# Performance work log

Hardware: AMD Instinct MI355X
Metric: run time of the kernel (lower is better)

Reference implementation:

```python
"""Hybrid chunk-causal streaming-encoder block (Hymba-style parallel head groups).

One trunk layer (DEPTH = 1), over all SEQ positions at once:
  mod  = SiLU(c) @ W_ada + b_ada -> adaLN (shift, scale, gate) for the mixer and the FFN sub-layer
  h    = RMSNorm(x) * (1 + scale) + shift
  P    = h @ W_in  (single combined input projection; columns partitioned as
         [conv B | conv C | conv h | MLA q-latent | MLA kv-latent | MLA rotary key])
  conv group : B * causal_depthwise_conv3(C * h_conv)           (D_MODEL/2 channels, 8 groups)
  MLA group  : multi-head latent attention, low-rank q and kv, decoupled rotary key,
               block-causal chunk mask (CHUNK = 64), swept in 128-query blocks
  x    = x + gate * W_out(concat(groupRMS(conv), groupRMS(MLA)))
  h2   = RMSNorm(x) * (1 + scale2) + shift2
  x    = x + gate2 * PEER(h2)   (product-key retrieval over 128^2 single-neuron experts)
  y    = RMSNorm(x)

Inputs: x (BATCH, SEQ, D_MODEL) f32, c (BATCH, D_MODEL) f32, per-layer weights with leading DEPTH axis.
Output: (BATCH, SEQ, D_MODEL).
"""
import jax, jax.numpy as jnp
from jax import lax
import numpy as np

D_MODEL = 2048
BATCH = 4
SEQ = 2048
DEPTH = 1

CHUNK = 64
Q_BLOCK = 128
D_CONV = D_MODEL // 2
CONV_GROUPS = 8
CONV_K = 3
QK_NOPE = 128
QK_ROPE = 64
V_HEAD = 128
MLA_HEADS = (D_MODEL // 2) // V_HEAD
D_ATTN_OUT = MLA_HEADS * V_HEAD
Q_LORA = D_MODEL // 4
KV_LORA = D_MODEL // 4
ROPE_THETA = 10000.0
D_MIX = D_CONV + D_ATTN_OUT
IN_SPLIT_SIZES = (D_CONV, D_CONV, D_CONV, Q_LORA, KV_LORA, QK_ROPE)
IN_COLS = sum(IN_SPLIT_SIZES)
PEER_HEADS = 8
PEER_N_KEYS = 128
PEER_N_EXPERTS = PEER_N_KEYS * PEER_N_KEYS
PEER_QDIM = 256
PEER_TOPK = 16
PEER_TOKEN_BLOCK = 128
N_MOD = 6
EPS = 1e-6
NEG_INF = -1e30


def rms_norm(x, g):
    x32 = x.astype(jnp.float32)
    y = x32 * lax.rsqrt(jnp.mean(x32 * x32, axis=-1, keepdims=True) + EPS)
    return (y * g.astype(jnp.float32)).astype(x.dtype)


def group_rms_norm(x, g, n_groups):
    shp = x.shape
    xg = x.reshape(shp[:-1] + (n_groups, shp[-1] // n_groups)).astype(jnp.float32)
    y = xg * lax.rsqrt(jnp.mean(xg * xg, axis=-1, keepdims=True) + EPS)
    return (y.reshape(shp) * g.astype(jnp.float32)).astype(x.dtype)


def rope_tables(seq, dim):
    inv = 1.0 / (ROPE_THETA ** (jnp.arange(0, dim, 2, dtype=jnp.float32) / dim))
    ang = jnp.arange(seq, dtype=jnp.float32)[:, None] * inv[None, :]
    return jnp.cos(ang), jnp.sin(ang)


def apply_rope(x, cos, sin):
    x32 = x.astype(jnp.float32)
    x1, x2 = jnp.split(x32, 2, axis=-1)
    out = jnp.concatenate([x1 * cos - x2 * sin, x2 * cos + x1 * sin], axis=-1)
    return out.astype(x.dtype)


def short_conv_mixer(b_gate, c_gate, h, conv_w):
    z = c_gate * h
    seq = z.shape[1]
    zp = jnp.pad(z, ((0, 0), (CONV_K - 1, 0), (0, 0)))
    y = conv_w[0] * zp[:, 0:seq]
    for k in range(1, CONV_K):
        y = y + conv_w[k] * zp[:, k:k + seq]
    return b_gate * y


def mla_attention(q_lat, kv_lat, k_rope_raw, g_q_lat, w_uq, g_kv_lat, w_ukv):
    bsz, seq, _ = q_lat.shape
    q = (rms_norm(q_lat, g_q_lat) @ w_uq).reshape(bsz, seq, MLA_HEADS, QK_NOPE + QK_ROPE)
    q_nope, q_rope = q[..., :QK_NOPE], q[..., QK_NOPE:]
    kv = (rms_norm(kv_lat, g_kv_lat) @ w_ukv).reshape(bsz, seq, MLA_HEADS, QK_NOPE + V_HEAD)
    k_nope, v = kv[..., :QK_NOPE], kv[..., QK_NOPE:]
    cos, sin = rope_tables(seq, QK_ROPE)
    q_rope = apply_rope(q_rope, cos[None, :, None, :], sin[None, :, None, :])
    k_rope = apply_rope(k_rope_raw, cos[None], sin[None])
    scale = (QK_NOPE + QK_ROPE) ** -0.5
    chunk_id = jnp.arange(seq) // CHUNK
    outs = []
    for blk in range(seq // Q_BLOCK):
        q0, q1 = blk * Q_BLOCK, (blk + 1) * Q_BLOCK
        s = (jnp.einsum('bqhd,bkhd->bhqk', q_nope[:, q0:q1], k_nope[:, :q1])
             + jnp.einsum('bqhr,bkr->bhqk', q_rope[:, q0:q1], k_rope[:, :q1])).astype(jnp.float32) * scale
        mask = chunk_id[None, :q1] <= chunk_id[q0:q1, None]
        s = jnp.where(mask, s, NEG_INF)
        p = jax.nn.softmax(s, axis=-1).astype(v.dtype)
        outs.append(jnp.einsum('bhqk,bkhd->bqhd', p, v[:, :q1]))
    o = jnp.concatenate(outs, axis=1)
    return o.reshape(bsz, seq, D_ATTN_OUT)


def peer_ffn(h, w_q, sub_keys, u_tab, v_tab):
    bsz, seq, d = h.shape
    q = (h @ w_q).reshape(bsz, seq, PEER_HEADS, 2, PEER_QDIM // 2)
    scores = jnp.einsum('bshpd,hpnd->bshpn', q, sub_keys).astype(jnp.float32)
    top_v, top_i = lax.top_k(scores, PEER_TOPK)
    cand = top_v[..., 0, :, None] + top_v[..., 1, None, :]
    cand = cand.reshape(bsz, seq, PEER_HEADS, PEER_TOPK * PEER_TOPK)
    best_v, best_i = lax.top_k(cand, PEER_TOPK)
    i1 = jnp.take_along_axis(top_i[..., 0, :], best_i // PEER_TOPK, axis=-1)
    i2 = jnp.take_along_axis(top_i[..., 1, :], best_i % PEER_TOPK, axis=-1)
    expert = i1 * PEER_N_KEYS + i2
    gate = jax.nn.softmax(best_v, axis=-1).astype(h.dtype)
    n_sel = PEER_HEADS * PEER_TOPK
    n_blk = (bsz * seq) // PEER_TOKEN_BLOCK
    hb = h.reshape(n_blk, PEER_TOKEN_BLOCK, d)
    eb = expert.reshape(n_blk, PEER_TOKEN_BLOCK, n_sel)
    gb = gate.reshape(n_blk, PEER_TOKEN_BLOCK, n_sel)

    def token_block(args):
        hx, ids, g = args
        u = u_tab[ids]
        a = jnp.einsum('td,tnd->tn', hx, u)
        act = jax.nn.gelu(a, approximate=False) * g
        return jnp.einsum('tn,tnd->td', act, v_tab[ids])

    out = lax.map(token_block, (hb, eb, gb))
    return out.reshape(bsz, seq, d)


def setup_inputs(seed: int = 0) -> dict:
    key = jax.random.key(seed)
    ks = jax.random.split(key, 20)
    f32 = jnp.float32
    nrm = lambda k, shape, s: jax.random.normal(k, shape, f32) * s
    gain = lambda k, shape: 1.0 + 0.02 * jax.random.normal(k, shape, f32)
    L = DEPTH
    return {
        'x': jax.random.normal(ks[0], (BATCH, SEQ, D_MODEL), f32),
        'c': jax.random.normal(ks[1], (BATCH, D_MODEL), f32),
        'w_ada': nrm(ks[2], (L, D_MODEL, N_MOD * D_MODEL), 0.5 * D_MODEL ** -0.5),
        'b_ada': nrm(ks[3], (L, N_MOD * D_MODEL), 0.02),
        'g_norm_mix': gain(ks[4], (L, D_MODEL)),
        'w_in': nrm(ks[5], (L, D_MODEL, IN_COLS), D_MODEL ** -0.5),
        'conv_w': nrm(ks[6], (L, CONV_K, D_CONV), CONV_K ** -0.5),
        'g_q_lat': gain(ks[7], (L, Q_LORA)),
        'w_uq': nrm(ks[8], (L, Q_LORA, MLA_HEADS * (QK_NOPE + QK_ROPE)), Q_LORA ** -0.5),
        'g_kv_lat': gain(ks[9], (L, KV_LORA)),
        'w_ukv': nrm(ks[10], (L, KV_LORA, MLA_HEADS * (QK_NOPE + V_HEAD)), KV_LORA ** -0.5),
        'g_out_conv': gain(ks[11], (L, D_CONV)),
        'g_out_attn': gain(ks[12], (L, D_ATTN_OUT)),
        'w_out': nrm(ks[13], (L, D_MIX, D_MODEL), D_MIX ** -0.5),
        'g_norm_ffn': gain(ks[14], (L, D_MODEL)),
        'peer_w_q': nrm(ks[15], (L, D_MODEL, PEER_HEADS * PEER_QDIM), D_MODEL ** -0.5),
        'peer_sub_keys': nrm(ks[16], (L, PEER_HEADS, 2, PEER_N_KEYS, PEER_QDIM // 2), (PEER_QDIM // 2) ** -0.5),
        'peer_u': nrm(ks[17], (L, PEER_N_EXPERTS, D_MODEL), D_MODEL ** -0.5),
        'peer_v': nrm(ks[18], (L, PEER_N_EXPERTS, D_MODEL), PEER_HEADS ** -0.5),
        'g_final': gain(ks[19], (D_MODEL,)),
    }


def reference(x, c, w_ada, b_ada, g_norm_mix, w_in, conv_w, g_q_lat, w_uq, g_kv_lat, w_ukv,
              g_out_conv, g_out_attn, w_out, g_norm_ffn, peer_w_q, peer_sub_keys, peer_u, peer_v, g_final):
    split_at = np.cumsum(IN_SPLIT_SIZES)[:-1].tolist()
    c_act = jax.nn.silu(c)
    for l in range(DEPTH):
        mod = c_act @ w_ada[l] + b_ada[l]
        sh_m, sc_m, gt_m, sh_f, sc_f, gt_f = [m[:, None, :] for m in jnp.split(mod, N_MOD, axis=-1)]
        h = rms_norm(x, g_norm_mix[l]) * (1 + sc_m) + sh_m
        proj = h @ w_in[l]
        b_g, c_g, h_c, q_lat, kv_lat, k_rope_raw = jnp.split(proj, split_at, axis=-1)
        conv_out = short_conv_mixer(b_g, c_g, h_c, conv_w[l])
        attn_out = mla_attention(q_lat, kv_lat, k_rope_raw, g_q_lat[l], w_uq[l],
                                 g_kv_lat[l], w_ukv[l])
        merged = jnp.concatenate([group_rms_norm(conv_out, g_out_conv[l], CONV_GROUPS),
                                  group_rms_norm(attn_out, g_out_attn[l], MLA_HEADS)], axis=-1)
        x = x + gt_m * (merged @ w_out[l])
        h2 = rms_norm(x, g_norm_ffn[l]) * (1 + sc_f) + sh_f
        x = x + gt_f * peer_ffn(h2, peer_w_q[l], peer_sub_keys[l], peer_u[l], peer_v[l])
    return rms_norm(x, g_final)
```

## Files before the change

kernel.hip:

```cpp
#include <hip/hip_runtime.h>
#include <cstdio>
#include <cstdint>

#ifndef N_LAUNCH_PER_PHASE
#define N_LAUNCH_PER_PHASE 0
#endif

#define DI __device__ __forceinline__
typedef unsigned short u16;
typedef __attribute__((ext_vector_type(8))) short bf16x8;
typedef __attribute__((ext_vector_type(16))) float f32x16;
typedef __attribute__((ext_vector_type(2))) __bf16 bf2_t;
typedef __attribute__((ext_vector_type(2))) float f2_t;
typedef __attribute__((ext_vector_type(4))) unsigned u32x4;
typedef __attribute__((ext_vector_type(2))) unsigned u32x2;
typedef __attribute__((ext_vector_type(4))) float f32x4v;
DI float4 nt_load4(const float* p) { const f32x4v t = __builtin_nontemporal_load((const f32x4v*)p); return make_float4(t[0], t[1], t[2], t[3]); }
DI void nt_store4(void* p, unsigned a, unsigned b, unsigned c, unsigned d) { const u32x4 t = {a, b, c, d}; __builtin_nontemporal_store(t, (u32x4*)p); }
#define MFMA(a, b, c) __builtin_amdgcn_mfma_f32_32x32x16_bf16((a), (b), (c), 0, 0, 0)

constexpr int T_ = 8192, D_ = 2048, S_ = 2048;
constexpr int INC = 4160;
constexpr float EPS = 1e-6f;
constexpr int NPH = 13;

constexpr size_t al256(size_t x) { return (x + 255) & ~(size_t)255; }
constexpr size_t WS_BAR = 0;
constexpr size_t WS_MOD = 32768;
constexpr size_t WS_ROPE = WS_MOD + al256(4 * 12288 * 4);
constexpr size_t WS_WINT = WS_ROPE + al256(2048 * 32 * 8);
constexpr size_t WS_WUQT = WS_WINT + al256((size_t)4224 * 2048 * 2);
constexpr size_t WS_WUKVT = WS_WUQT + al256((size_t)1536 * 512 * 2);
constexpr size_t WS_WOUTT = WS_WUKVT + al256((size_t)2048 * 512 * 2);
constexpr size_t WS_WQT = WS_WOUTT + al256((size_t)2048 * 2048 * 2);
constexpr size_t WS_SK = WS_WQT + al256((size_t)2048 * 2048 * 2);
constexpr size_t WS_U = WS_SK + al256((size_t)262144 * 2);
constexpr size_t WS_V = WS_U + al256((size_t)16384 * 2048);
constexpr size_t WS_H = WS_V + al256((size_t)16384 * 2048);
constexpr size_t WS_P = WS_H + al256((size_t)T_ * D_ * 2);
constexpr size_t WS_Q = WS_P + al256((size_t)T_ * INC * 2);
constexpr size_t WS_K = WS_Q + al256((size_t)T_ * 1536 * 2);
constexpr size_t WS_VT = WS_K + al256((size_t)T_ * 1536 * 2);
constexpr size_t WS_MG = WS_VT + al256((size_t)T_ * 1024 * 2);
constexpr size_t WS_X1 = WS_MG + al256((size_t)T_ * D_ * 2);
constexpr size_t WS_IDS = WS_X1 + al256((size_t)T_ * D_ * 4);
constexpr size_t WS_GATE = WS_IDS + al256((size_t)T_ * 128 * 4);
constexpr size_t WS_USC = WS_GATE + al256((size_t)T_ * 128 * 4);
constexpr size_t WS_VSC = WS_USC + 65536;
constexpr size_t WS_MODP = WS_VSC + 65536;
constexpr size_t WS_ACT = WS_MODP + al256((size_t)4 * 4 * 12288 * 4);
constexpr size_t WS_H2Q = WS_ACT + al256((size_t)T_ * 128 * 4);
constexpr size_t WS_HSC = WS_H2Q + al256((size_t)T_ * D_);
constexpr size_t WS_SSQ = WS_HSC + al256((size_t)T_ * 4);
constexpr size_t WS_END = WS_SSQ + al256((size_t)T_ * 16 * 4);
constexpr size_t WS_PA = WS_MG;
constexpr size_t WS_OUTP = WS_Q;
static_assert(WS_VT + (size_t)T_ * 1024 * 2 - WS_Q >= (size_t)T_ * D_ * 4, "OUTP alias");
static_assert((size_t)8 * T_ * 128 * 4 <= (size_t)T_ * D_ * 2, "PA alias");

constexpr int LDS_BYTES = 16 + 2 * 2 * 128 * 72 * 2 + 512;

struct Params {
  const float* in[20];
  float* out;
  char* ws;
  int ph_lo, ph_hi, coop, pad;
};

DI unsigned pk2(float a, float b) { f2_t v = {a, b}; bf2_t r = __builtin_convertvector(v, bf2_t); return __builtin_bit_cast(unsigned, r); }
DI float bflo(unsigned u) { return __uint_as_float(u << 16); }
DI float bfhi(unsigned u) { return __uint_as_float(u & 0xffff0000u); }
DI float dot2(unsigned a, unsigned b, float c) { return __builtin_amdgcn_fdot2_f32_bf16(__builtin_bit_cast(bf2_t, a), __builtin_bit_cast(bf2_t, b), c, false); }
DI float wave_sum(float v) {
#pragma unroll
  for (int o = 32; o >= 1; o >>= 1) v += __shfl_xor(v, o);
  return v;
}

#define XB_TMO      128
#define XB_XCNT(j)  (256  + 64 * (j))
#define XB_XSUB(j)  (1280 + 64 * (j))
#define XB_XGEN(j)  (2304 + 64 * (j))
#define XB_TOP      3328
#define XB_TOPGEN   3392
#define XCD_BAR_WORDS 3456
#define XB_SPIN_CAP (1u << 22)
#define LAS __attribute__((address_space(3)))
DI unsigned xb_ld(unsigned* p) { return __hip_atomic_load(p, __ATOMIC_RELAXED, __HIP_MEMORY_SCOPE_AGENT); }
DI unsigned xb_add(unsigned* p, unsigned v) { return __hip_atomic_fetch_add(p, v, __ATOMIC_RELAXED, __HIP_MEMORY_SCOPE_AGENT); }
DI unsigned xb_xcc_id() { return (unsigned)__builtin_amdgcn_s_getreg((3 << 11) | 20) & 0xFu; }
#define XB_SPIN(cond, bar) do { unsigned _sp = 0; while (cond) { __builtin_amdgcn_s_sleep(1); \
    if ((++_sp & 255u) == 0u) { if (xb_ld(&(bar)[XB_TMO])) break; if (_sp > XB_SPIN_CAP) { atomicAdd(&(bar)[XB_TMO], 1u); break; } } } } while (0)
struct XcdBarrier { unsigned* bar; unsigned x; volatile LAS unsigned* st; };
DI XcdBarrier xcd_barrier_post(unsigned* bar, volatile LAS unsigned* st) {
  XcdBarrier b; b.bar = bar; b.x = xb_xcc_id(); b.st = st;
  if (threadIdx.x == 0) (void)xb_add(&bar[XB_XCNT(b.x)], 1u);
  return b;
}
DI void xcd_barrier_complete(unsigned* bar, unsigned x, unsigned& nloc, unsigned& nx) {
  const unsigned G = gridDim.x * gridDim.y * gridDim.z;
  unsigned sum, cnt, mine, sp = 0u;
  for (;;) {
    sum = 0u; cnt = 0u; mine = 0u;
#pragma unroll
    for (unsigned j = 0; j < 16; ++j) { const unsigned c = xb_ld(&bar[XB_XCNT(j)]); sum += c; cnt += (c > 0u) ? 1u : 0u; mine = (j == x) ? c : mine; }
    if (sum == G) break;
    __builtin_amdgcn_s_sleep(1);
    if ((++sp & 255u) == 0u) { if (xb_ld(&bar[XB_TMO])) break; if (sp > XB_SPIN_CAP) { atomicAdd(&bar[XB_TMO], 1u); break; } }
  }
  nloc = mine > 0u ? mine : 1u; nx = cnt > 0u ? cnt : 1u;
}
DI void xcd_barrier(const XcdBarrier& b) {
  asm volatile("s_waitcnt vmcnt(0)" ::: "memory");
  __syncthreads();
  if (threadIdx.x == 0) {
    unsigned* bar = b.bar;
    __builtin_amdgcn_s_waitcnt(0);
    unsigned nloc = b.st[0], nx = b.st[1];
    if (nloc == 0u) { xcd_barrier_complete(bar, b.x, nloc, nx); b.st[0] = nloc; b.st[1] = nx; }
    const unsigned old = xb_add(&bar[XB_XSUB(b.x)], 1u);
    const unsigned gen = old / nloc;
    if (old + 1u == (gen + 1u) * nloc) {
      __builtin_amdgcn_fence(__ATOMIC_RELEASE, "agent");
      asm volatile("s_waitcnt vmcnt(0)" ::: "memory");
      const unsigned og = xb_add(&bar[XB_TOP], 1u);
      const unsigned tg = og / nx;
      if (og + 1u == (tg + 1u) * nx) xb_add(&bar[XB_TOPGEN], 1u);
      else XB_SPIN(xb_ld(&bar[XB_TOPGEN]) == tg, bar);
      __builtin_amdgcn_fence(__ATOMIC_ACQUIRE, "agent");
      xb_add(&bar[XB_XGEN(b.x)], 1u);
      asm volatile("s_waitcnt vmcnt(0)" ::: "memory");
    } else {
      XB_SPIN(xb_ld(&bar[XB_XGEN(b.x)]) == gen, bar);
      __builtin_amdgcn_fence(__ATOMIC_ACQUIRE, "agent");
      asm volatile("s_waitcnt vmcnt(0)" ::: "memory");
    }
  }
  __syncthreads();
}

template <bool SWAP, class Epi>
DI void gemm_tile(const u16* __restrict__ A, int lda, const u16* __restrict__ Bt, int ldb, int K, int m0, int n0, char* smem, Epi&& epi) {
  u16* As = (u16*)(smem + 16);
  u16* Bs = As + 2 * 128 * 72;
  const int tid = threadIdx.x, lane = tid & 63, w = tid >> 6, wm = w >> 1, wn = w & 1;
  const int r = lane & 31, hi = lane >> 5;
  f32x16 acc[2][2];
#pragma unroll
  for (int a = 0; a < 2; ++a)
#pragma unroll
    for (int b = 0; b < 2; ++b)
#pragma unroll
      for (int i = 0; i < 16; ++i) acc[a][b][i] = 0.f;
  const int srow = tid >> 3, skc = tid & 7;
  const u16* ag = A + (size_t)(m0 + srow) * lda + skc * 8;
  const u16* bg = Bt + (size_t)(n0 + srow) * ldb + skc * 8;
  u32x4 ra[4], rb[4];
#pragma unroll
  for (int i = 0; i < 4; ++i) { ra[i] = *(const u32x4*)(ag + (size_t)i * 32 * lda); rb[i] = *(const u32x4*)(bg + (size_t)i * 32 * ldb); }
  __syncthreads();
#pragma unroll
  for (int i = 0; i < 4; ++i) { *(u32x4*)(As + (srow + 32 * i) * 72 + skc * 8) = ra[i]; *(u32x4*)(Bs + (srow + 32 * i) * 72 + skc * 8) = rb[i]; }
  __syncthreads();
  const int KT = K >> 6;
  for (int kt = 0; kt < KT; ++kt) {
    const int buf = kt & 1;
    if (kt + 1 < KT) {
      const int k0 = (kt + 1) << 6;
#pragma unroll
      for (int i = 0; i < 4; ++i) { ra[i] = *(const u32x4*)(ag + (size_t)i * 32 * lda + k0); rb[i] = *(const u32x4*)(bg + (size_t)i * 32 * ldb + k0); }
    }
    const u16* Asb = As + buf * 128 * 72 + (wm * 64 + r) * 72 + hi * 8;
    const u16* Bsb = Bs + buf * 128 * 72 + (wn * 64 + r) * 72 + hi * 8;
#pragma unroll
    for (int ks = 0; ks < 4; ++ks) {
      bf16x8 af[2], bfr[2];
      af[0] = *(const bf16x8*)(Asb + ks * 16);
      af[1] = *(const bf16x8*)(Asb + 32 * 72 + ks * 16);
      bfr[0] = *(const bf16x8*)(Bsb + ks * 16);
      bfr[1] = *(const bf16x8*)(Bsb + 32 * 72 + ks * 16);
#pragma unroll
      for (int mi = 0; mi < 2; ++mi)
#pragma unroll
        for (int ni = 0; ni < 2; ++ni) {
          if (SWAP) acc[mi][ni] = MFMA(bfr[ni], af[mi], acc[mi][ni]);
          else acc[mi][ni] = MFMA(af[mi], bfr[ni], acc[mi][ni]);
        }
    }
    if (kt + 1 < KT) {
      const int nb = buf ^ 1;
#pragma unroll
      for (int i = 0; i < 4; ++i) { *(u32x4*)(As + nb * 128 * 72 + (srow + 32 * i) * 72 + skc * 8) = ra[i]; *(u32x4*)(Bs + nb * 128 * 72 + (srow + 32 * i) * 72 + skc * 8) = rb[i]; }
    }
    __syncthreads();
  }
  epi(acc, m0 + wm * 64, n0 + wn * 64, r, hi);
}

DI void tile_rstd512(const u16* __restrict__ A, int lda, int m0, float* rs) {
  const int tid = threadIdx.x, row = tid >> 1, half = tid & 1;
  const uint4* p = (const uint4*)(A + (size_t)(m0 + row) * lda + half * 256);
  float ss = 0.f;
#pragma unroll 8
  for (int i = 0; i < 32; ++i) {
    uint4 v = p[i];
    ss = dot2(v.x, v.x, ss); ss = dot2(v.y, v.y, ss); ss = dot2(v.z, v.z, ss); ss = dot2(v.w, v.w, ss);
  }
  ss += __shfl_xor(ss, 1);
  if (half == 0) rs[row] = rsqrtf(ss * (1.f / 512.f) + EPS);
}

DI void transpose_item(const float* __restrict__ src, int N, int K, const float* __restrict__ scale, u16* __restrict__ dst, int tk, int tn, char* smem) {
  float* tile = (float*)(smem + 16);
  const int t = threadIdx.x;
  __syncthreads();
  {
    const int rr = t >> 4, c4 = (t & 15) * 4;
#pragma unroll
    for (int ps = 0; ps < 4; ++ps) {
      const int kk = ps * 16 + rr, k = tk * 64 + kk;
      float4 v = nt_load4(src + (size_t)k * N + tn * 64 + c4);
      const float sc = scale ? scale[k] : 1.f;
      tile[kk * 65 + c4 + 0] = v.x * sc; tile[kk * 65 + c4 + 1] = v.y * sc; tile[kk * 65 + c4 + 2] = v.z * sc; tile[kk * 65 + c4 + 3] = v.w * sc;
    }
  }
  __syncthreads();
  {
    const int n = t & 63, kc = (t >> 6) * 16;
    unsigned o[8];
#pragma unroll
    for (int j = 0; j < 8; ++j) o[j] = pk2(tile[(kc + 2 * j) * 65 + n], tile[(kc + 2 * j + 1) * 65 + n]);
    uint4* d = (uint4*)(dst + (size_t)(tn * 64 + n) * K + tk * 64 + kc);
    d[0] = make_uint4(o[0], o[1], o[2], o[3]); d[1] = make_uint4(o[4], o[5], o[6], o[7]);
  }
}

DI void convert_item(const float* __restrict__ src, u16* __restrict__ dst, size_t base) {
  const int t = threadIdx.x;
#pragma unroll
  for (int st = 0; st < 4; ++st) {
    const size_t idx = base + st * 2048 + t * 8;
    float4 a = *(const float4*)(src + idx), b = *(const float4*)(src + idx + 4);
    *(uint4*)(dst + idx) = make_uint4(pk2(a.x, a.y), pk2(a.z, a.w), pk2(b.x, b.y), pk2(b.z, b.w));
  }
}

DI float wave_max(float v) {
#pragma unroll
  for (int o = 32; o >= 1; o >>= 1) v = fmaxf(v, __shfl_xor(v, o));
  return v;
}
DI void fp8_rows_item(const float* __restrict__ src, unsigned char* __restrict__ dst, float* __restrict__ scales, int item) {
  const int lane = threadIdx.x & 63, w = threadIdx.x >> 6;
  const int row = item * 4 + w;
  const float* sr = src + (size_t)row * 2048 + lane * 16;
  float4 v[8];
  float amax = 0.f;
#pragma unroll
  for (int j = 0; j < 2; ++j)
#pragma unroll
    for (int q = 0; q < 4; ++q) {
      const float4 t = nt_load4(sr + 1024 * j + q * 4);
      v[j * 4 + q] = t;
      amax = fmaxf(amax, fmaxf(fmaxf(fabsf(t.x), fabsf(t.y)), fmaxf(fabsf(t.z), fabsf(t.w))));
    }
  amax = wave_max(amax);
  int e = 0;
  if (amax > 0.f) e = (int)floorf(log2f(384.f / amax));
  e = e < -100 ? -100 : (e > 100 ? 100 : e);
  const float sc = ldexpf(1.f, e);
  if (lane == 0) scales[row] = ldexpf(1.f, -e);
#pragma unroll
  for (int j = 0; j < 2; ++j) {
    unsigned d[4];
#pragma unroll
    for (int q = 0; q < 4; ++q) {
      const float4 t = v[j * 4 + q];
      unsigned pk = __builtin_amdgcn_cvt_pk_fp8_f32(t.x * sc, t.y * sc, 0, false);
      pk = __builtin_amdgcn_cvt_pk_fp8_f32(t.z * sc, t.w * sc, pk, true);
      d[q] = pk;
    }
    nt_store4(dst + (size_t)row * 2048 + 1024 * j + lane * 16, d[0], d[1], d[2], d[3]);
  }
}

DI unsigned pack_i8x4(float a, float b, float c, float d) {
  const int ia = __float2int_rn(a), ib = __float2int_rn(b), ic = __float2int_rn(c), id = __float2int_rn(d);
  return (unsigned)(ia & 0xff) | ((unsigned)(ib & 0xff) << 8) | ((unsigned)(ic & 0xff) << 16) | ((unsigned)id << 24);
}
DI void i8_rows_item(const float* __restrict__ src, unsigned char* __restrict__ dst, float* __restrict__ scales, int item) {
  const int lane = threadIdx.x & 63, w = threadIdx.x >> 6;
  const int row = item * 4 + w;
  const float* sr = src + (size_t)row * 2048 + lane * 16;
  float4 v[8];
  float amax = 0.f;
#pragma unroll
  for (int j = 0; j < 2; ++j)
#pragma unroll
    for (int q = 0; q < 4; ++q) {
      const float4 t = nt_load4(sr + 1024 * j + q * 4);
      v[j * 4 + q] = t;
      amax = fmaxf(amax, fmaxf(fmaxf(fabsf(t.x), fabsf(t.y)), fmaxf(fabsf(t.z), fabsf(t.w))));
    }
  amax = wave_max(amax);
  const float sc = amax > 0.f ? 127.f / amax : 0.f;
  if (lane == 0) scales[row] = amax * (1.f / 127.f);
#pragma unroll
  for (int j = 0; j < 2; ++j) {
    unsigned d[4];
#pragma unroll
    for (int q = 0; q < 4; ++q) { const float4 t = v[j * 4 + q]; d[q] = pack_i8x4(t.x * sc, t.y * sc, t.z * sc, t.w * sc); }
    nt_store4(dst + (size_t)row * 2048 + 1024 * j + lane * 16, d[0], d[1], d[2], d[3]);
  }
}

DI void mod_item(const Params& p, int item, char* smem) {
  float* cact = (float*)(smem + 16);
  float* red = cact + 4 * 512;
  const int t = threadIdx.x;
  const int cgi = item % 192, ksp = item / 192, kbase = ksp * 512;
  const float* c = p.in[1]; const float* W = p.in[2];
  float* mod = (float*)(p.ws + WS_MODP);
  __syncthreads();
  for (int i = t; i < 4 * 512; i += 256) { float v = c[(i >> 9) * 2048 + kbase + (i & 511)]; cact[i] = v / (1.f + __expf(-v)); }
  __syncthreads();
  const int cq = t & 15, kl = t >> 4, c0 = cgi * 64;
  float acc[4][4];
#pragma unroll
  for (int b = 0; b < 4; ++b)
#pragma unroll
    for (int j = 0; j < 4; ++j) acc[b][j] = 0.f;
  const float* wp = W + (size_t)(kbase + kl) * 12288 + c0 + cq * 4;
#pragma unroll 8
  for (int i = 0; i < 32; ++i) {
    const int k = kl + 16 * i;
    float4 w4 = nt_load4(wp + (size_t)i * 16 * 12288);
#pragma unroll
    for (int b = 0; b < 4; ++b) {
      const float a = cact[b * 512 + k];
      acc[b][0] += a * w4.x; acc[b][1] += a * w4.y; acc[b][2] += a * w4.z; acc[b][3] += a * w4.w;
    }
  }
#pragma unroll
  for (int b = 0; b < 4; ++b)
#pragma unroll
// ... 178 lines not shown
  for (int it = (itx == 0 ? t_begin : NQ + NKV + NKR + bid); it < (itx == 0 ? NQ + NKV : NQ + NKV + NKR + NCV); it += (itx == 0 ? t_step : G)) {
    if (it < NQ) {
      const int tn = it / 64, tm = it % 64;
      __syncthreads();
      if (threadIdx.x < 128) { const float4* sp = (const float4*)(SSQ + (size_t)(tm * 128 + threadIdx.x) * 16); const float4 a = sp[0], b = sp[1]; rs[threadIdx.x] = rsqrtf((((a.x + a.y) + (a.z + a.w)) + ((b.x + b.y) + (b.z + b.w))) * (1.f / 512.f) + EPS); }
      gemm_tile<true>(P + 3072, INC, (const u16*)(p.ws + WS_WUQT), 512, 512, tm * 128, tn * 128, smem, [&](f32x16 (&acc)[2][2], int mb, int nb, int r, int hi) __attribute__((always_inline)) {
        const bool is_rope = ((nb >> 6) % 3) == 2;
#pragma unroll
        for (int mi = 0; mi < 2; ++mi) {
          const int row = mb + mi * 32 + r;
          const float sc = rs[row - tm * 128] * qscale;
          const int pos = row & (S_ - 1);
#pragma unroll
          for (int g = 0; g < 4; ++g) {
            const int j = hi * 4 + 8 * g;
            float a0[4], a1[4];
#pragma unroll
            for (int e = 0; e < 4; ++e) { a0[e] = acc[mi][0][4 * g + e] * sc; a1[e] = acc[mi][1][4 * g + e] * sc; }
            if (is_rope) {
#pragma unroll
              for (int e = 0; e < 4; ++e) {
                const float2 cs = rope[pos * 32 + j + e];
                const float x1 = a0[e], x2 = a1[e];
                a0[e] = x1 * cs.x - x2 * cs.y; a1[e] = x2 * cs.x + x1 * cs.y;
              }
            }
            *(uint2*)(Q + (size_t)row * 1536 + nb + j) = make_uint2(pk2(a0[0], a0[1]), pk2(a0[2], a0[3]));
            *(uint2*)(Q + (size_t)row * 1536 + nb + 32 + j) = make_uint2(pk2(a1[0], a1[1]), pk2(a1[2], a1[3]));
          }
        }
      });
    } else if (it < NQ + NKV) {
      const int j2 = it - NQ, tn = j2 / 64, tm = j2 % 64;
      __syncthreads();
      if (threadIdx.x < 128) { const float4* sp = (const float4*)(SSQ + (size_t)(tm * 128 + threadIdx.x) * 16 + 8); const float4 a = sp[0], b = sp[1]; rs[threadIdx.x] = rsqrtf((((a.x + a.y) + (a.z + a.w)) + ((b.x + b.y) + (b.z + b.w))) * (1.f / 512.f) + EPS); }
      const int head = tn >> 1;
      if ((tn & 1) == 0) {
        gemm_tile<true>(P + 3584, INC, (const u16*)(p.ws + WS_WUKVT), 512, 512, tm * 128, tn * 128, smem, [&](f32x16 (&acc)[2][2], int mb, int nb, int r, int hi) __attribute__((always_inline)) {
#pragma unroll
          for (int mi = 0; mi < 2; ++mi) {
            const int row = mb + mi * 32 + r;
            const float sc = rs[row - tm * 128];
#pragma unroll
            for (int ni = 0; ni < 2; ++ni)
#pragma unroll
              for (int g = 0; g < 4; ++g) {
                const int d = (nb & 127) + ni * 32 + hi * 4 + 8 * g;
                *(uint2*)(Kb + (size_t)row * 1536 + head * 192 + d) = make_uint2(pk2(acc[mi][ni][4 * g] * sc, acc[mi][ni][4 * g + 1] * sc), pk2(acc[mi][ni][4 * g + 2] * sc, acc[mi][ni][4 * g + 3] * sc));
              }
          }
        });
      } else {
        gemm_tile<false>(P + 3584, INC, (const u16*)(p.ws + WS_WUKVT), 512, 512, tm * 128, tn * 128, smem, [&](f32x16 (&acc)[2][2], int mb, int nb, int r, int hi) __attribute__((always_inline)) {
#pragma unroll
          for (int mi = 0; mi < 2; ++mi)
#pragma unroll
            for (int g = 0; g < 4; ++g) {
              const int row0 = mb + mi * 32 + hi * 4 + 8 * g;
              const float s0 = rs[row0 - tm * 128], s1 = rs[row0 + 1 - tm * 128], s2 = rs[row0 + 2 - tm * 128], s3 = rs[row0 + 3 - tm * 128];
              const int b = row0 >> 11, t = row0 & (S_ - 1);
#pragma unroll
              for (int ni = 0; ni < 2; ++ni) {
                const int d = (nb & 127) + ni * 32 + r;
                *(uint2*)(VT + ((size_t)((b * 8 + head) * 128 + d)) * S_ + t) = make_uint2(pk2(acc[mi][ni][4 * g] * s0, acc[mi][ni][4 * g + 1] * s1), pk2(acc[mi][ni][4 * g + 2] * s2, acc[mi][ni][4 * g + 3] * s3));
              }
            }
        });
      }
    } else if (it < NQ + NKV + NKR) {
      const int j2 = it - NQ - NKV;
      const int row = j2 * 8 + (threadIdx.x >> 5), j = threadIdx.x & 31, pos = row & (S_ - 1);
      const float x1 = bflo((unsigned)P[(size_t)row * INC + 4096 + j]), x2 = bflo((unsigned)P[(size_t)row * INC + 4096 + 32 + j]);
      const float2 cs = rope[pos * 32 + j];
      const float o1 = x1 * cs.x - x2 * cs.y, o2 = x2 * cs.x + x1 * cs.y;
      const u16 b1 = (u16)(pk2(o1, 0.f) & 0xffffu), b2 = (u16)(pk2(o2, 0.f) & 0xffffu);
#pragma unroll
      for (int h = 0; h < 8; ++h) { Kb[(size_t)row * 1536 + h * 192 + 128 + j] = b1; Kb[(size_t)row * 1536 + h * 192 + 160 + j] = b2; }
    } else {
      const int j2 = it - NQ - NKV - NKR;
      const int wi = j2 * 4 + (threadIdx.x >> 6), lane = threadIdx.x & 63;
      const int g = wi & 7, run = wi >> 3;
      const int row0 = run * 16, t0 = row0 & (S_ - 1);
      const int ch = g * 128 + lane * 2;
      const float* cw = p.in[6];
      const float w00 = cw[ch], w01 = cw[ch + 1], w10 = cw[1024 + ch], w11 = cw[1024 + ch + 1], w20 = cw[2048 + ch], w21 = cw[2048 + ch + 1];
      float zm1a = 0.f, zm1b = 0.f, zm2a = 0.f, zm2b = 0.f;
      if (t0 > 0) {
        const unsigned c1 = *(const unsigned*)(P + (size_t)(row0 - 1) * INC + 1024 + ch), h1 = *(const unsigned*)(P + (size_t)(row0 - 1) * INC + 2048 + ch);
        const unsigned c2 = *(const unsigned*)(P + (size_t)(row0 - 2) * INC + 1024 + ch), h2 = *(const unsigned*)(P + (size_t)(row0 - 2) * INC + 2048 + ch);
        zm1a = bflo(c1) * bflo(h1); zm1b = bfhi(c1) * bfhi(h1); zm2a = bflo(c2) * bflo(h2); zm2b = bfhi(c2) * bfhi(h2);
      }
#pragma unroll 4
      for (int tt = 0; tt < 16; ++tt) {
        const size_t ro = (size_t)(row0 + tt) * INC;
        const unsigned bb = *(const unsigned*)(P + ro + ch), cc = *(const unsigned*)(P + ro + 1024 + ch), hh = *(const unsigned*)(P + ro + 2048 + ch);
        const float za = bflo(cc) * bflo(hh), zb = bfhi(cc) * bfhi(hh);
        const float ya = bflo(bb) * (w00 * zm2a + w10 * zm1a + w20 * za), yb = bfhi(bb) * (w01 * zm2b + w11 * zm1b + w21 * zb);
        zm2a = zm1a; zm2b = zm1b; zm1a = za; zm1b = zb;
        const float ss = wave_sum(ya * ya + yb * yb);
        const float rstd = rsqrtf(ss * (1.f / 128.f) + EPS);
        *(unsigned*)(MG + (size_t)(row0 + tt) * D_ + ch) = pk2(ya * rstd, yb * rstd);
      }
    }
  }
}

DI void phase4(const Params& p, char* smem) {
  const u16* Q = (const u16*)(p.ws + WS_Q); const u16* Kb = (const u16*)(p.ws + WS_K); const u16* VT = (const u16*)(p.ws + WS_VT);
  u16* MG = (u16*)(p.ws + WS_MG);
  u16* Ks = (u16*)(smem + 16);
  u16* Vs = Ks + 64 * 200;
  float* mrg = (float*)(smem + 16);
  const int tid = threadIdx.x, lane = tid & 63, w = tid >> 6, qh = w & 1, kh = w >> 1, r = lane & 31, hi = lane >> 5;
  for (int it = blockIdx.x; it < 512; it += gridDim.x) {
    const int xq = it & 7, jq = it >> 3, bh = xq + 8 * (jq >> 4);
    const int pi = jq & 15, h = bh & 7, b = bh >> 3;
    for (int sub = 0; sub < 2; ++sub) {
      const int c = sub ? (31 - pi) : pi;
      const size_t qrow = (size_t)b * S_ + c * 64 + qh * 32 + r;
      bf16x8 qf[12];
#pragma unroll
      for (int ks = 0; ks < 12; ++ks) qf[ks] = *(const bf16x8*)(Q + qrow * 1536 + h * 192 + ks * 16 + hi * 8);
      f32x16 O[4];
#pragma unroll
      for (int dt = 0; dt < 4; ++dt)
#pragma unroll
        for (int i = 0; i < 16; ++i) O[dt][i] = 0.f;
      float m = -1e30f, l = 0.f;
      u32x4 kr[6]; u32x4 vr[4];
      const u16* kg = Kb + ((size_t)b * S_ + (tid >> 2)) * 1536 + h * 192 + (tid & 3) * 8;
      const u16* vg = VT + ((size_t)((b * 8 + h) * 128 + (tid >> 1))) * S_ + (tid & 1) * 8;
      u16* ksw = Ks + (tid >> 2) * 200 + (tid & 3) * 8;
      u16* vsw = Vs + (tid >> 1) * 68 + (tid & 1) * 8;
      auto load_tile = [&]() __attribute__((always_inline)) {
#pragma unroll
        for (int i = 0; i < 6; ++i) kr[i] = *(const u32x4*)(kg + i * 32);
#pragma unroll
        for (int i = 0; i < 4; ++i) vr[i] = *(const u32x4*)(vg + i * 16);
        kg += 64 * 1536; vg += 64;
      };
      load_tile();
      for (int kt = 0; kt <= c; ++kt) {
        __syncthreads();
#pragma unroll
        for (int i = 0; i < 6; ++i) *(u32x4*)(ksw + i * 32) = kr[i];
#pragma unroll
        for (int i = 0; i < 4; ++i) { u32x2 lo2 = {vr[i][0], vr[i][1]}, hi2 = {vr[i][2], vr[i][3]}; *(u32x2*)(vsw + i * 16) = lo2; *(u32x2*)(vsw + i * 16 + 4) = hi2; }
        __syncthreads();
        if (kt < c) load_tile();
        f32x16 s;
#pragma unroll
        for (int i = 0; i < 16; ++i) s[i] = 0.f;
        const u16* kp = Ks + (kh * 32 + r) * 200 + hi * 8;
#pragma unroll
        for (int ks = 0; ks < 12; ++ks) { bf16x8 kf = *(const bf16x8*)(kp + ks * 16); s = MFMA(kf, qf[ks], s); }
        float mx = s[0];
#pragma unroll
        for (int i = 1; i < 16; ++i) mx = fmaxf(mx, s[i]);
        mx = fmaxf(mx, __shfl_xor(mx, 32));
        const float mn = fmaxf(m, mx);
        const float alpha = __builtin_amdgcn_exp2f(m - mn);
        const bool resc = __builtin_amdgcn_ballot_w64(mn > m) != 0ull;
        m = mn;
        float rsum = 0.f;
#pragma unroll
        for (int i = 0; i < 16; ++i) { s[i] = __builtin_amdgcn_exp2f(s[i] - mn); rsum += s[i]; }
        l = l * alpha + rsum;
        if (resc) {
#pragma unroll
          for (int dt = 0; dt < 4; ++dt)
#pragma unroll
            for (int i = 0; i < 16; ++i) O[dt][i] *= alpha;
        }
#pragma unroll
        for (int st = 0; st < 2; ++st) {
          uint4 pu = make_uint4(pk2(s[8 * st], s[8 * st + 1]), pk2(s[8 * st + 2], s[8 * st + 3]), pk2(s[8 * st + 4], s[8 * st + 5]), pk2(s[8 * st + 6], s[8 * st + 7]));
          const bf16x8 pf = __builtin_bit_cast(bf16x8, pu);
#pragma unroll
          for (int dt = 0; dt < 4; ++dt) {
            const u16* vp = Vs + (dt * 32 + r) * 68 + kh * 32 + 16 * st + 4 * hi;
            uint2 v0 = *(const uint2*)vp, v1 = *(const uint2*)(vp + 8);
            const bf16x8 vf = __builtin_bit_cast(bf16x8, make_uint4(v0.x, v0.y, v1.x, v1.y));
            O[dt] = MFMA(vf, pf, O[dt]);
          }
        }
      }
      l += __shfl_xor(l, 32);
      __syncthreads();
      float* mq = mrg + qh * 66 * 64;
      if (kh == 1) {
#pragma unroll
        for (int dt = 0; dt < 4; ++dt)
#pragma unroll
          for (int i = 0; i < 16; ++i) mq[(dt * 16 + i) * 64 + lane] = O[dt][i];
        mq[64 * 64 + lane] = m; mq[65 * 64 + lane] = l;
      }
      __syncthreads();
      if (kh == 0) {
        const float m1 = mq[64 * 64 + lane], l1 = mq[65 * 64 + lane];
        const float mt = fmaxf(m, m1), a0 = exp2f(m - mt), a1 = exp2f(m1 - mt);
        const float inv = 1.f / (l * a0 + l1 * a1);
        float ss = 0.f;
#pragma unroll
        for (int dt = 0; dt < 4; ++dt)
#pragma unroll
          for (int i = 0; i < 16; ++i) { const float o = (O[dt][i] * a0 + mq[(dt * 16 + i) * 64 + lane] * a1) * inv; O[dt][i] = o; ss += o * o; }
        ss += __shfl_xor(ss, 32);
        const float rstd = rsqrtf(ss * (1.f / 128.f) + EPS);
#pragma unroll
        for (int dt = 0; dt < 4; ++dt)
#pragma unroll
          for (int g = 0; g < 4; ++g) {
            const int d = dt * 32 + hi * 4 + 8 * g;
            *(uint2*)(MG + qrow * D_ + 1024 + h * 128 + d) = make_uint2(pk2(O[dt][4 * g] * rstd, O[dt][4 * g + 1] * rstd), pk2(O[dt][4 * g + 2] * rstd, O[dt][4 * g + 3] * rstd));
          }
      }
    }
  }
}

DI void phase5(const Params& p, char* smem) {
  const u16* MG = (const u16*)(p.ws + WS_MG); const u16* W = (const u16*)(p.ws + WS_WOUTT);
  const float* X = p.in[0]; const float* mod = (const float*)(p.ws + WS_MOD); u16* X1 = (u16*)(p.ws + WS_X1);
  for (int it = blockIdx.x; it < 64 * 16; it += gridDim.x) {
    const int tn = it / 64, tm = it % 64;
    gemm_tile<true>(MG, D_, W, D_, D_, tm * 128, tn * 128, smem, [&](f32x16 (&acc)[2][2], int mb, int nb, int r, int hi) __attribute__((always_inline)) {
#pragma unroll
      for (int mi = 0; mi < 2; ++mi) {
        const int row = mb + mi * 32 + r, b = row >> 11;
        const float* gt = mod + b * 12288 + 2 * 2048;
#pragma unroll
        for (int ni = 0; ni < 2; ++ni)
#pragma unroll
          for (int g = 0; g < 4; ++g) {
            const int col = nb + ni * 32 + hi * 4 + 8 * g;
            const float4 xv = *(const float4*)(X + (size_t)row * D_ + col), gv = *(const float4*)(gt + col);
            float4 o;
            o.x = xv.x + gv.x * acc[mi][ni][4 * g]; o.y = xv.y + gv.y * acc[mi][ni][4 * g + 1]; o.z = xv.z + gv.z * acc[mi][ni][4 * g + 2]; o.w = xv.w + gv.w * acc[mi][ni][4 * g + 3];
            *(uint2*)(X1 + (size_t)row * D_ + col) = make_uint2(pk2(o.x, o.y), pk2(o.z, o.w));
          }
      }
    });
  }
}

DI void phase7(const Params& p, char* smem) {
  const u16* H2 = (const u16*)(p.ws + WS_H); const u16* W = (const u16*)(p.ws + WS_WQT); u16* PQ = (u16*)(p.ws + WS_P);
  for (int it = blockIdx.x; it < 64 * 16; it += gridDim.x) {
    const int tn = it / 64, tm = it % 64;
    gemm_tile<true>(H2, D_, W, D_, D_, tm * 128, tn * 128, smem, [&](f32x16 (&acc)[2][2], int mb, int nb, int r, int hi) __attribute__((always_inline)) {
#pragma unroll
      for (int mi = 0; mi < 2; ++mi)
#pragma unroll
        for (int ni = 0; ni < 2; ++ni)
#pragma unroll
          for (int g = 0; g < 4; ++g) {
            const int row = mb + mi * 32 + r, col = nb + ni * 32 + hi * 4 + 8 * g;
            *(uint2*)(PQ + (size_t)row * D_ + col) = make_uint2(pk2(acc[mi][ni][4 * g], acc[mi][ni][4 * g + 1]), pk2(acc[mi][ni][4 * g + 2], acc[mi][ni][4 * g + 3]));
          }
    });
  }
}

DI unsigned f2ord(float v) { unsigned u = __float_as_uint(v); return u ^ ((unsigned)((int)u >> 31) | 0x80000000u); }
#define TOPK_INSERT(keys, x) { _Pragma("unroll") for (int _j = 0; _j < 16; ++_j) { const unsigned _h = max(keys[_j], x); x = min(keys[_j], x); keys[_j] = _h; } }
DI void phase8(const Params& p, char* smem) {
  const u16* PQ = (const u16*)(p.ws + WS_P); const u16* SK = (const u16*)(p.ws + WS_SK);
  int* IDS = (int*)(p.ws + WS_IDS); float* GATE = (float*)(p.ws + WS_GATE);
  float* sc = (float*)(smem + 16);
  const int tid = threadIdx.x, lane = tid & 63, w = tid >> 6, r = lane & 31, hi = lane >> 5;
  for (int it = blockIdx.x; it < 128 * 8; it += gridDim.x) {
    const int h = it & 7, tile = it >> 3;
    const int pp = w >> 1, rh = w & 1;
    __syncthreads();
    {
      f32x16 acc[4];
#pragma unroll
      for (int nt = 0; nt < 4; ++nt)
#pragma unroll
        for (int i = 0; i < 16; ++i) acc[nt][i] = 0.f;
      const u16* ap = PQ + (size_t)(tile * 64 + rh * 32 + r) * D_ + h * 256 + pp * 128 + hi * 8;
      const u16* bp = SK + ((size_t)(h * 2 + pp) * 128 + r) * 128 + hi * 8;
#pragma unroll
      for (int ks = 0; ks < 8; ++ks) {
        const bf16x8 af = *(const bf16x8*)(ap + ks * 16);
#pragma unroll
        for (int nt = 0; nt < 4; ++nt) { const bf16x8 bf = *(const bf16x8*)(bp + nt * 32 * 128 + ks * 16); acc[nt] = MFMA(af, bf, acc[nt]); }
      }
#pragma unroll
      for (int nt = 0; nt < 4; ++nt)
#pragma unroll
        for (int i = 0; i < 16; ++i) sc[(pp * 64 + rh * 32 + hi * 4 + (i & 3) + 8 * (i >> 2)) * 129 + nt * 32 + r] = acc[nt][i];
    }
    __syncthreads();
    {
      const int rowi = tid & 127, half = tid >> 7;
      float* row = sc + rowi * 129;
      unsigned* mk = (unsigned*)(smem + 16 + 128 * 129 * 4);
      unsigned keys[16];
#pragma unroll
      for (int j = 0; j < 16; ++j) keys[j] = 0u;
#pragma unroll 4
      for (int n2 = 0; n2 < 64; ++n2) {
        const int n = half * 64 + n2;
        unsigned x = (f2ord(row[n]) & 0xFFFFFF80u) | (unsigned)(127 - n);
        TOPK_INSERT(keys, x);
      }
      if (half == 1) {
#pragma unroll
        for (int j = 0; j < 16; ++j) mk[j * 128 + rowi] = keys[j];
      }
      __syncthreads();
      if (half == 0) {
#pragma unroll
        for (int j = 0; j < 16; ++j) { unsigned x = mk[j * 128 + rowi]; TOPK_INSERT(keys, x); }
        float vals[16];
#pragma unroll
        for (int j = 0; j < 16; ++j) vals[j] = row[127 - (keys[j] & 127u)];
#pragma unroll
        for (int j = 0; j < 16; ++j) { row[j] = vals[j]; row[16 + j] = __int_as_float((int)(127 - (keys[j] & 127u))); }
      }
    }
    __syncthreads();
    if (tid < 64) {
      const float* ra = sc + tid * 129; const float* rb = sc + (64 + tid) * 129;
      float a[16], bq[16];
#pragma unroll
      for (int j = 0; j < 16; ++j) { a[j] = ra[j]; bq[j] = rb[j]; }
      unsigned keys[16];
#pragma unroll
      for (int j = 0; j < 16; ++j) keys[j] = 0u;
#pragma unroll
      for (int i = 0; i < 16; ++i)
#pragma unroll
        for (int j = 0; j < 16; ++j)
          if ((i + 1) * (j + 1) <= 16) {
            unsigned x = (f2ord(a[i] + bq[j]) & 0xFFFFFF00u) | (unsigned)(255 - (i * 16 + j));
// ... 255 lines not shown
```

Measured before the change: 1.170 ms.

## Deepen GEMM global prefetch and software-pipeline LDS fragment loads in GEMM and attention

The GEMM tile loop now keeps two k-tiles of global loads in flight in registers, unrolled by two. It also double-buffers the LDS fragment reads across k-steps, with sched_barriers separating the loads from the MFMAs. The attention kernel gets the same treatment: it prefetches K fragments four steps ahead and issues the V fragment LDS reads before the softmax so they overlap. The aim is to hide global and LDS latency behind the MFMA work. The cost is more register pressure, which may reduce occupancy, and the sched_barriers may block better compiler scheduling.

```diff
diff --git a/kernel.hip b/kernel.hip
--- a/kernel.hip
+++ b/kernel.hip
@@ -155,42 +155,65 @@
   const int srow = tid >> 3, skc = tid & 7;
   const u16* ag = A + (size_t)(m0 + srow) * lda + skc * 8;
   const u16* bg = Bt + (size_t)(n0 + srow) * ldb + skc * 8;
-  u32x4 ra[4], rb[4];
-#pragma unroll
-  for (int i = 0; i < 4; ++i) { ra[i] = *(const u32x4*)(ag + (size_t)i * 32 * lda); rb[i] = *(const u32x4*)(bg + (size_t)i * 32 * ldb); }
-  __syncthreads();
-#pragma unroll
-  for (int i = 0; i < 4; ++i) { *(u32x4*)(As + (srow + 32 * i) * 72 + skc * 8) = ra[i]; *(u32x4*)(Bs + (srow + 32 * i) * 72 + skc * 8) = rb[i]; }
+  u16* asw = As + srow * 72 + skc * 8;
+  u16* bsw = Bs + srow * 72 + skc * 8;
+  u32x4 ra0[4], rb0[4], ra1[4], rb1[4];
+#pragma unroll
+  for (int i = 0; i < 4; ++i) { ra0[i] = *(const u32x4*)(ag + (size_t)i * 32 * lda); rb0[i] = *(const u32x4*)(bg + (size_t)i * 32 * ldb); }
+#pragma unroll
+  for (int i = 0; i < 4; ++i) { ra1[i] = *(const u32x4*)(ag + (size_t)i * 32 * lda + 64); rb1[i] = *(const u32x4*)(bg + (size_t)i * 32 * ldb + 64); }
+  __syncthreads();
+#pragma unroll
+  for (int i = 0; i < 4; ++i) { *(u32x4*)(asw + 32 * i * 72) = ra0[i]; *(u32x4*)(bsw + 32 * i * 72) = rb0[i]; }
   __syncthreads();
   const int KT = K >> 6;
-  for (int kt = 0; kt < KT; ++kt) {
-    const int buf = kt & 1;
-    if (kt + 1 < KT) {
-      const int k0 = (kt + 1) << 6;
-#pragma unroll
-      for (int i = 0; i < 4; ++i) { ra[i] = *(const u32x4*)(ag + (size_t)i * 32 * lda + k0); rb[i] = *(const u32x4*)(bg + (size_t)i * 32 * ldb + k0); }
-    }
-    const u16* Asb = As + buf * 128 * 72 + (wm * 64 + r) * 72 + hi * 8;
-    const u16* Bsb = Bs + buf * 128 * 72 + (wn * 64 + r) * 72 + hi * 8;
+  const u16* Asb = As + (wm * 64 + r) * 72 + hi * 8;
+  const u16* Bsb = Bs + (wn * 64 + r) * 72 + hi * 8;
+  auto compute = [&](int buf) __attribute__((always_inline)) {
+    bf16x8 af[2][2], bfr[2][2];
+    af[0][0] = *(const bf16x8*)(Asb + buf * 128 * 72);
+    af[0][1] = *(const bf16x8*)(Asb + buf * 128 * 72 + 32 * 72);
+    bfr[0][0] = *(const bf16x8*)(Bsb + buf * 128 * 72);
+    bfr[0][1] = *(const bf16x8*)(Bsb + buf * 128 * 72 + 32 * 72);
 #pragma unroll
     for (int ks = 0; ks < 4; ++ks) {
-      bf16x8 af[2], bfr[2];
-      af[0] = *(const bf16x8*)(Asb + ks * 16);
-      af[1] = *(const bf16x8*)(Asb + 32 * 72 + ks * 16);
-      bfr[0] = *(const bf16x8*)(Bsb + ks * 16);
-      bfr[1] = *(const bf16x8*)(Bsb + 32 * 72 + ks * 16);
+      const int c = ks & 1, n = c ^ 1;
+      if (ks < 3) {
+        af[n][0] = *(const bf16x8*)(Asb + buf * 128 * 72 + (ks + 1) * 16);
+        af[n][1] = *(const bf16x8*)(Asb + buf * 128 * 72 + 32 * 72 + (ks + 1) * 16);
+        bfr[n][0] = *(const bf16x8*)(Bsb + buf * 128 * 72 + (ks + 1) * 16);
+        bfr[n][1] = *(const bf16x8*)(Bsb + buf * 128 * 72 + 32 * 72 + (ks + 1) * 16);
+      }
+      __builtin_amdgcn_sched_barrier(0);
 #pragma unroll
       for (int mi = 0; mi < 2; ++mi)
 #pragma unroll
         for (int ni = 0; ni < 2; ++ni) {
-          if (SWAP) acc[mi][ni] = MFMA(bfr[ni], af[mi], acc[mi][ni]);
-          else acc[mi][ni] = MFMA(af[mi], bfr[ni], acc[mi][ni]);
+          if (SWAP) acc[mi][ni] = MFMA(bfr[c][ni], af[c][mi], acc[mi][ni]);
+          else acc[mi][ni] = MFMA(af[c][mi], bfr[c][ni], acc[mi][ni]);
         }
-    }
-    if (kt + 1 < KT) {
-      const int nb = buf ^ 1;
-#pragma unroll
-      for (int i = 0; i < 4; ++i) { *(u32x4*)(As + nb * 128 * 72 + (srow + 32 * i) * 72 + skc * 8) = ra[i]; *(u32x4*)(Bs + nb * 128 * 72 + (srow + 32 * i) * 72 + skc * 8) = rb[i]; }
+      __builtin_amdgcn_sched_barrier(0);
+    }
+  };
+  for (int kt = 0; kt < KT; kt += 2) {
+    if (kt + 2 < KT) {
+      const int k0 = (kt + 2) << 6;
+#pragma unroll
+      for (int i = 0; i < 4; ++i) { ra0[i] = *(const u32x4*)(ag + (size_t)i * 32 * lda + k0); rb0[i] = *(const u32x4*)(bg + (size_t)i * 32 * ldb + k0); }
+    }
+    compute(0);
+#pragma unroll
+    for (int i = 0; i < 4; ++i) { *(u32x4*)(asw + 128 * 72 + 32 * i * 72) = ra1[i]; *(u32x4*)(bsw + 128 * 72 + 32 * i * 72) = rb1[i]; }
+    __syncthreads();
+    if (kt + 3 < KT) {
+      const int k0 = (kt + 3) << 6;
+#pragma unroll
+      for (int i = 0; i < 4; ++i) { ra1[i] = *(const u32x4*)(ag + (size_t)i * 32 * lda + k0); rb1[i] = *(const u32x4*)(bg + (size_t)i * 32 * ldb + k0); }
+    }
+    compute(1);
+    if (kt + 2 < KT) {
+#pragma unroll
+      for (int i = 0; i < 4; ++i) { *(u32x4*)(asw + 32 * i * 72) = ra0[i]; *(u32x4*)(bsw + 32 * i * 72) = rb0[i]; }
     }
     __syncthreads();
   }
@@ -675,8 +698,26 @@
 #pragma unroll
         for (int i = 0; i < 16; ++i) s[i] = 0.f;
         const u16* kp = Ks + (kh * 32 + r) * 200 + hi * 8;
-#pragma unroll
-        for (int ks = 0; ks < 12; ++ks) { bf16x8 kf = *(const bf16x8*)(kp + ks * 16); s = MFMA(kf, qf[ks], s); }
+        {
+          bf16x8 kf[4];
+#pragma unroll
+          for (int i = 0; i < 4; ++i) kf[i] = *(const bf16x8*)(kp + i * 16);
+#pragma unroll
+          for (int ks = 0; ks < 12; ++ks) {
+            __builtin_amdgcn_sched_barrier(0);
+            s = MFMA(kf[ks & 3], qf[ks], s);
+            if (ks + 4 < 12) kf[ks & 3] = *(const bf16x8*)(kp + (ks + 4) * 16);
+          }
+          __builtin_amdgcn_sched_barrier(0);
+        }
+        bf16x8 vf0[4];
+#pragma unroll
+        for (int dt = 0; dt < 4; ++dt) {
+          const u16* vp = Vs + (dt * 32 + r) * 68 + kh * 32 + 4 * hi;
+          const u32x2 v0 = *(const u32x2*)vp, v1 = *(const u32x2*)(vp + 8);
+          const u32x4 vv = {v0[0], v0[1], v1[0], v1[1]};
+          vf0[dt] = __builtin_bit_cast(bf16x8, vv);
+        }
         float mx = s[0];
 #pragma unroll
         for (int i = 1; i < 16; ++i) mx = fmaxf(mx, s[i]);
@@ -695,17 +736,23 @@
 #pragma unroll
             for (int i = 0; i < 16; ++i) O[dt][i] *= alpha;
         }
-#pragma unroll
-        for (int st = 0; st < 2; ++st) {
-          uint4 pu = make_uint4(pk2(s[8 * st], s[8 * st + 1]), pk2(s[8 * st + 2], s[8 * st + 3]), pk2(s[8 * st + 4], s[8 * st + 5]), pk2(s[8 * st + 6], s[8 * st + 7]));
-          const bf16x8 pf = __builtin_bit_cast(bf16x8, pu);
+        {
+          const u32x4 pu0 = {pk2(s[0], s[1]), pk2(s[2], s[3]), pk2(s[4], s[5]), pk2(s[6], s[7])};
+          const u32x4 pu1 = {pk2(s[8], s[9]), pk2(s[10], s[11]), pk2(s[12], s[13]), pk2(s[14], s[15])};
+          const bf16x8 pf0 = __builtin_bit_cast(bf16x8, pu0), pf1 = __builtin_bit_cast(bf16x8, pu1);
+          bf16x8 vf1[4];
 #pragma unroll
           for (int dt = 0; dt < 4; ++dt) {
-            const u16* vp = Vs + (dt * 32 + r) * 68 + kh * 32 + 16 * st + 4 * hi;
-            uint2 v0 = *(const uint2*)vp, v1 = *(const uint2*)(vp + 8);
-            const bf16x8 vf = __builtin_bit_cast(bf16x8, make_uint4(v0.x, v0.y, v1.x, v1.y));
-            O[dt] = MFMA(vf, pf, O[dt]);
+            const u16* vp = Vs + (dt * 32 + r) * 68 + kh * 32 + 16 + 4 * hi;
+            const u32x2 v0 = *(const u32x2*)vp, v1 = *(const u32x2*)(vp + 8);
+            const u32x4 vv = {v0[0], v0[1], v1[0], v1[1]};
+            vf1[dt] = __builtin_bit_cast(bf16x8, vv);
           }
+          __builtin_amdgcn_sched_barrier(0);
+#pragma unroll
+          for (int dt = 0; dt < 4; ++dt) O[dt] = MFMA(vf0[dt], pf0, O[dt]);
+#pragma unroll
+          for (int dt = 0; dt < 4; ++dt) O[dt] = MFMA(vf1[dt], pf1, O[dt]);
         }
       }
       l += __shfl_xor(l, 32);
```

Result: faster. 1.140 ms (-2.6%).
